# Performance work log

Hardware: AMD Instinct MI355X
Metric: run time of the kernel (lower is better)

Reference implementation:

```python
"""Hybrid streaming encoder step, YOCO-style dual path.

Layers 0..N_A-1: RMSNorm -> multi-scale retention (RetNet, chunkwise-recurrent, per-token causal) -> residual,
                 RMSNorm -> SwiGLU -> residual.
After layer N_A-1 the residual stream is RMSNorm-ed once and projected to ONE shared K/V (grouped, 4 kv heads)
and per-head log-forget values log f = log_sigmoid(w_f.x + b_f).
Layers N_A..DEPTH-1: RMSNorm -> query proj -> forgetting attention (FoX) over the shared K/V with logit bias
                 F[t]-F[s] (F = cumsum log f), per-token causal, 128-query blocks -> residual; RMSNorm -> SwiGLU -> residual.
Final RMSNorm.

Inputs:
  x_prompt   (BATCH, SEQ, D_MODEL)        first SEQ frames of BATCH new streams (positions 0..SEQ-1)
  x_sample   (DEC_BATCH, DEC_SEQ, D_MODEL) next frames of running streams (positions PAST_LEN..)
  state_ret  (N_A, DEC_BATCH, RET_HEADS, RET_DK, RET_DV)   retention state per A layer
  cache_k    (DEC_BATCH, PAST_LEN, FOX_KV_HEADS, FOX_HD)   shared keys
  cache_v    (DEC_BATCH, PAST_LEN, FOX_KV_HEADS, FOX_HD)   shared values
  cache_logf (DEC_BATCH, PAST_LEN, FOX_HEADS)              shared per-row log-forget values
  then weights.
Output tuple:
  (y_prompt (BATCH,SEQ,D), y_sample (DEC_BATCH,DEC_SEQ,D),
   ret_state_prompt (N_A,BATCH,H,DK,DV), k_prompt (BATCH,SEQ,KVH,HD), v_prompt (BATCH,SEQ,KVH,HD),
   logf_prompt (BATCH,SEQ,FOX_HEADS),
   ret_state_sample (N_A,DEC_BATCH,H,DK,DV), k_sample (DEC_BATCH,DEC_SEQ,KVH,HD), v_sample (DEC_BATCH,DEC_SEQ,KVH,HD),
   logf_sample (DEC_BATCH,DEC_SEQ,FOX_HEADS))
"""
import jax, jax.numpy as jnp
from jax import lax

D_MODEL = 2048
BATCH = 4
SEQ = 8192
DEPTH = 2
DEC_BATCH = 8
DEC_SEQ = 32
PAST_LEN = 1024

CHUNK = 64
N_A = DEPTH // 2
N_B = DEPTH - N_A
RET_HEADS = 8
RET_DK = D_MODEL // RET_HEADS
RET_DV = 2 * D_MODEL // RET_HEADS
RET_QK = RET_HEADS * RET_DK
RET_V = RET_HEADS * RET_DV
ROPE_BASE = 10000.0
FOX_HEADS = 16
FOX_HD = D_MODEL // FOX_HEADS
FOX_KV_HEADS = 4
FOX_GROUP = FOX_HEADS // FOX_KV_HEADS
Q_BLOCK = 128
D_FF = -(-8 * D_MODEL // (3 * 256)) * 256
NORM_EPS = 1e-6
GN_EPS = 1e-5


F32 = jnp.float32


def _rmsnorm(x, g):
    x32 = x.astype(F32)
    y = x32 * lax.rsqrt(jnp.mean(x32 * x32, axis=-1, keepdims=True) + NORM_EPS)
    return (y * g.astype(F32)).astype(x.dtype)


def _swiglu(xn, wg, wu, wd):
    return (jax.nn.silu(xn @ wg) * (xn @ wu)) @ wd


def _rope(x, pos):
    half = x.shape[-1] // 2
    inv = ROPE_BASE ** (-jnp.arange(half, dtype=F32) / half)
    ang = pos.astype(F32)[:, None] * inv[None, :]
    cos = jnp.cos(ang)[None, :, None, :]
    sin = jnp.sin(ang)[None, :, None, :]
    x1, x2 = x[..., :half], x[..., half:]
    return jnp.concatenate([x1 * cos - x2 * sin, x1 * sin + x2 * cos], axis=-1)


def _log_gamma():
    return jnp.log(1.0 - jnp.exp2(-5.0 - jnp.arange(RET_HEADS, dtype=F32)))


def _ret_chunk(S, q, k, v, lg):
    c = q.shape[1]
    idx = jnp.arange(c, dtype=F32)
    diff = idx[:, None] - idx[None, :]
    dmask = jnp.where(diff >= 0, jnp.exp(lg[:, None, None] * jnp.maximum(diff, 0.0)), 0.0)
    scores = jnp.einsum('blhd,bmhd->bhlm', q, k) * dmask[None]
    inner = jnp.einsum('bhlm,bmhe->blhe', scores, v)
    cross = jnp.einsum('blhd,bhde->blhe', q, S) * jnp.exp(lg[None, :] * (idx[:, None] + 1.0))[None, :, :, None]
    kw = jnp.exp(lg[None, :] * (c - 1.0 - idx)[:, None])
    S_new = jnp.exp(lg * c)[None, :, None, None] * S + jnp.einsum('blhd,blhe->bhde', k * kw[None, :, :, None], v)
    return S_new, inner + cross


def _retention(xn, S0, pos, w_in, w_o):
    B, L, _ = xn.shape
    proj = xn @ w_in
    q, k, v, g = jnp.split(proj, [RET_QK, 2 * RET_QK, 2 * RET_QK + RET_V], axis=-1)
    q = _rope(q.reshape(B, L, RET_HEADS, RET_DK).astype(F32), pos)
    k = _rope(k.reshape(B, L, RET_HEADS, RET_DK).astype(F32), pos) * (RET_DK ** -0.5)
    v = v.reshape(B, L, RET_HEADS, RET_DV).astype(F32)
    c = min(CHUNK, L)
    n = L // c
    def to_chunks(t):
        return t.reshape(B, n, c, *t.shape[2:]).swapaxes(0, 1)
    lg = _log_gamma()
    S_fin, o = lax.scan(lambda S, xs: _ret_chunk(S, xs[0], xs[1], xs[2], lg), S0.astype(F32),
                        (to_chunks(q), to_chunks(k), to_chunks(v)))
    o = o.swapaxes(0, 1).reshape(B, L, RET_HEADS, RET_DV)
    mu = jnp.mean(o, axis=-1, keepdims=True)
    var = jnp.mean(jnp.square(o - mu), axis=-1, keepdims=True)
    o = (o - mu) * lax.rsqrt(var + GN_EPS)
    o = o.reshape(B, L, RET_V) * jax.nn.silu(g.astype(F32))
    return o.astype(xn.dtype) @ w_o, S_fin


def _shared_kv(h, norm_kv, w_k, w_v, w_f, b_f):
    B, L, _ = h.shape
    hn = _rmsnorm(h, norm_kv)
    k = (hn @ w_k).reshape(B, L, FOX_KV_HEADS, FOX_HD)
    v = (hn @ w_v).reshape(B, L, FOX_KV_HEADS, FOX_HD)
    logf = jax.nn.log_sigmoid((hn @ w_f).astype(F32) + b_f.astype(F32))
    return k, v, logf


def _fox_block(q, fq, qpos, k, v, fk, kpos):
    s = jnp.einsum('bqkgd,bskd->bkgqs', q, k).astype(F32) * (FOX_HD ** -0.5)
    s = s + jnp.transpose(fq, (0, 2, 3, 1))[..., None] - jnp.transpose(fk, (0, 2, 3, 1))[..., None, :]
    mask = kpos[None, :] <= qpos[:, None]
    p = jax.nn.softmax(jnp.where(mask, s, -jnp.inf), axis=-1)
    return jnp.einsum('bkgqs,bskd->bqkgd', p.astype(v.dtype), v)


def _fox(xn, k, v, F, q_start, w_q, w_o):
    B, Lq, _ = xn.shape
    Lk = k.shape[1]
    q = (xn @ w_q).reshape(B, Lq, FOX_KV_HEADS, FOX_GROUP, FOX_HD)
    Fk = F.reshape(B, Lk, FOX_KV_HEADS, FOX_GROUP)
    Fq = Fk[:, q_start:]
    kpos = jnp.arange(Lk)
    qpos = q_start + jnp.arange(Lq)
    qblk = min(Q_BLOCK, Lq)
    nb = Lq // qblk
    def blocks(t):
        return t.reshape(B, nb, qblk, *t.shape[2:]).swapaxes(0, 1)
    o = lax.map(lambda a: _fox_block(a[0], a[1], a[2], k, v, Fk, kpos),
                (blocks(q), blocks(Fq), qpos.reshape(nb, qblk)))
    o = o.swapaxes(0, 1).reshape(B, Lq, FOX_HEADS * FOX_HD)
    return o @ w_o


def setup_inputs(seed: int = 0) -> dict:
    key = jax.random.key(seed)
    ks = jax.random.split(key, 24)
    def w(k, shape, fan_in):
        return jax.random.normal(k, shape, F32) * (fan_in ** -0.5)
    def gain(k, shape):
        return 1.0 + 0.02 * jax.random.normal(k, shape, F32)
    return {
        'x_prompt': jax.random.normal(ks[0], (BATCH, SEQ, D_MODEL), F32),
        'x_sample': jax.random.normal(ks[1], (DEC_BATCH, DEC_SEQ, D_MODEL), F32),
        'state_ret': 0.5 * jax.random.normal(ks[2], (N_A, DEC_BATCH, RET_HEADS, RET_DK, RET_DV), F32),
        'cache_k': jax.random.normal(ks[3], (DEC_BATCH, PAST_LEN, FOX_KV_HEADS, FOX_HD), F32),
        'cache_v': jax.random.normal(ks[4], (DEC_BATCH, PAST_LEN, FOX_KV_HEADS, FOX_HD), F32),
        'cache_logf': jax.nn.log_sigmoid(4.0 + jax.random.normal(ks[5], (DEC_BATCH, PAST_LEN, FOX_HEADS), F32)),
        'norm_mix': gain(ks[6], (DEPTH, D_MODEL)),
        'norm_ffn': gain(ks[7], (DEPTH, D_MODEL)),
        'norm_kv': gain(ks[8], (D_MODEL,)),
        'norm_final': gain(ks[9], (D_MODEL,)),
        'w_ret_in': w(ks[10], (N_A, D_MODEL, 2 * RET_QK + 2 * RET_V), D_MODEL),
        'w_ret_o': w(ks[11], (N_A, RET_V, D_MODEL), RET_V),
        'w_kv_k': w(ks[12], (D_MODEL, FOX_KV_HEADS * FOX_HD), D_MODEL),
        'w_kv_v': w(ks[13], (D_MODEL, FOX_KV_HEADS * FOX_HD), D_MODEL),
        'w_kv_f': w(ks[14], (D_MODEL, FOX_HEADS), D_MODEL),
        'b_kv_f': jnp.linspace(1.0, 6.0, FOX_HEADS, dtype=F32) + 0.1 * jax.random.normal(ks[15], (FOX_HEADS,), F32),
        'w_fox_q': w(ks[16], (N_B, D_MODEL, FOX_HEADS * FOX_HD), D_MODEL),
        'w_fox_o': w(ks[17], (N_B, FOX_HEADS * FOX_HD, D_MODEL), FOX_HEADS * FOX_HD),
        'w_ffn_gate': w(ks[18], (DEPTH, D_MODEL, D_FF), D_MODEL),
        'w_ffn_up': w(ks[19], (DEPTH, D_MODEL, D_FF), D_MODEL),
        'w_ffn_down': w(ks[20], (DEPTH, D_FF, D_MODEL), D_FF),
    }


def reference(x_prompt, x_sample, state_ret, cache_k, cache_v, cache_logf, norm_mix, norm_ffn, norm_kv,
              norm_final, w_ret_in, w_ret_o, w_kv_k, w_kv_v, w_kv_f, b_kv_f, w_fox_q, w_fox_o,
              w_ffn_gate, w_ffn_up, w_ffn_down):
    Bp, Lp, _ = x_prompt.shape
    Ls = x_sample.shape[1]
    past = cache_k.shape[1]
    pos_p = jnp.arange(Lp)
    pos_s = past + jnp.arange(Ls)
    hp, hs = x_prompt, x_sample
    S_p_list, S_s_list = [], []
    for layer in range(DEPTH):
        if layer < N_A:
            S0p = jnp.zeros((Bp, RET_HEADS, RET_DK, RET_DV), F32)
            yp, Sp = _retention(_rmsnorm(hp, norm_mix[layer]), S0p, pos_p, w_ret_in[layer], w_ret_o[layer])
            ys, Ss = _retention(_rmsnorm(hs, norm_mix[layer]), state_ret[layer], pos_s, w_ret_in[layer], w_ret_o[layer])
            S_p_list.append(Sp)
            S_s_list.append(Ss)
        else:
            if layer == N_A:
                k_p, v_p, lf_p = _shared_kv(hp, norm_kv, w_kv_k, w_kv_v, w_kv_f, b_kv_f)
                k_s, v_s, lf_s = _shared_kv(hs, norm_kv, w_kv_k, w_kv_v, w_kv_f, b_kv_f)
                F_p = jnp.cumsum(lf_p, axis=1)
                k_all = jnp.concatenate([cache_k.astype(k_s.dtype), k_s], axis=1)
                v_all = jnp.concatenate([cache_v.astype(v_s.dtype), v_s], axis=1)
                F_s = jnp.cumsum(jnp.concatenate([cache_logf.astype(F32), lf_s], axis=1), axis=1)
            j = layer - N_A
            yp = _fox(_rmsnorm(hp, norm_mix[layer]), k_p, v_p, F_p, 0, w_fox_q[j], w_fox_o[j])
            ys = _fox(_rmsnorm(hs, norm_mix[layer]), k_all, v_all, F_s, past, w_fox_q[j], w_fox_o[j])
        hp = hp + yp
        hs = hs + ys
        hp = hp + _swiglu(_rmsnorm(hp, norm_ffn[layer]), w_ffn_gate[layer], w_ffn_up[layer], w_ffn_down[layer])
        hs = hs + _swiglu(_rmsnorm(hs, norm_ffn[layer]), w_ffn_gate[layer], w_ffn_up[layer], w_ffn_down[layer])
    y_prompt = _rmsnorm(hp, norm_final)
    y_sample = _rmsnorm(hs, norm_final)
    ret_state_prompt = jnp.stack(S_p_list, axis=0)
    ret_state_sample = jnp.stack(S_s_list, axis=0)
    return (y_prompt, y_sample, ret_state_prompt, k_p, v_p, lf_p, ret_state_sample, k_s, v_s, lf_s)
```

## Files before the change

### kernel.hip

```cpp
#include <hip/hip_runtime.h>
#include <hip/hip_cooperative_groups.h>
#include <cstdio>
#include <cstdint>
namespace cg = cooperative_groups;
__device__ __forceinline__ int opaque_tid() { int t = threadIdx.x; asm volatile("" : "+v"(t)); return t; }
namespace pg8 {
#define PG8_LAS __attribute__((address_space(3)))
typedef unsigned short bf16_t;
typedef short bf16x8 __attribute__((ext_vector_type(8)));
typedef float f32x4 __attribute__((ext_vector_type(4)));
typedef unsigned u32x4 __attribute__((ext_vector_type(4)));
constexpr int BM = 256, BK = 64, HALF = 128, HTB = HALF * BK * 2  , STAGE_BYTES = 8 * HTB, NXCD = 8, WGM = 4;

__host__ __device__ __forceinline__ int lds_byte(int r, int c) { const int st = (r >> 4) * 2 + (c >> 5), rr = r & 15, cc = c & 31, ob = rr * 64 + cc * 2; return st * 1024 + (ob ^ (((ob >> 9) & 1) << 5)); }
__host__ __device__ __forceinline__ void stage_rc(int b, int& R, int& C) { const int st = b / 1024, sb = b % 1024, swz = sb ^ (((sb >> 9) & 1) << 5); R = (st >> 1) * 16 + swz / 64; C = (st & 1) * 32 + (swz % 64) / 2; }
__host__ __device__ __forceinline__ int perm32(int rho) { const int n = rho >> 4, i = rho & 15; return 8 * (i >> 2) + 4 * n + (i & 3); }

struct Unit { int pm, pn; };
struct Gemm { const bf16_t* A; const bf16_t* Bt; int M, N, K, lda; };

struct StaticOrder {
    int nM, nN, nwg, G, c;
    __host__ __device__ void init(int M, int N, int G_, int c_) { nM = M / BM; nN = N / BM; nwg = nM * nN; G = G_; c = c_; }
    __host__ __device__ bool next(int i, Unit& u) const {
// ... 107 lines not shown
                for (int m = 0; m < 4; ++m)
#pragma unroll
                    for (int n = 0; n < 2; ++n) acc[a][b][m][n] = (f32x4){0.f, 0.f, 0.f, 0.f};
        cur = nxt; cA = nA; cB = nB; ++ui;
        if constexpr (ALIGN_EPI) { if (wr == 1) PG8_BAR; }
    }
    PG8_WAIT_V(0);
    if constexpr (!ALIGN_EPI) { if (wr == 0) PG8_BAR; }
    PG8_BAR;
    if constexpr (Epi::AFTER_DRAIN) { E.fused(acc, cur, wr, wc, fr, fq, lds, wid, lane); S.done(cur); }
#undef PG8_SA
#undef PG8_SB
#undef PG8_STAGE
#undef PG8_LDA
#undef PG8_LDB
#undef PG8_MMA
#undef PG8_WAIT_V
#undef PG8_WAIT_L
#undef PG8_BAR
#undef PG8_SCHED
}
}
constexpr int DM = 2048, TP = 32768, TSMP = 256, TALL = 33024, SEQ = 8192, NPROJ = 12288, DFF = 5632, PASTL = 1024, LKS = 1056;
#define GAS __attribute__((address_space(1)))
#define LAS __attribute__((address_space(3)))
typedef unsigned short bf16_t;
typedef float f32x4 __attribute__((ext_vector_type(4)));
typedef unsigned u32x4 __attribute__((ext_vector_type(4)));
typedef unsigned u32x2 __attribute__((ext_vector_type(2)));
typedef short bf16x8 __attribute__((ext_vector_type(8)));
typedef short s16x4 __attribute__((ext_vector_type(4)));

namespace pg8 {
__device__ __forceinline__ float silu_f(float g) { return g * __builtin_amdgcn_rcpf(1.0f + __builtin_amdgcn_exp2f(-1.4426950408889634f * g)); }
struct EpiBf16P {
    static constexpr bool PERM = true, AFTER_DRAIN = false;
    bf16_t* O; int ldc;
    __device__ __forceinline__ void operator()(const f32x4 (&acc)[2][2][4][2], const Unit& u, int wr, int wc, int fr, int fq) const {
        const int row0 = u.pm * BM + wr * 64 + fr, col0 = u.pn * BM + wc * 32 + 8 * fq;
#pragma unroll
        for (int ai = 0; ai < 2; ++ai)
#pragma unroll
            for (int m = 0; m < 4; ++m) { bf16_t* rowp = O + (size_t)(row0 + ai * HALF + m * 16) * ldc + col0;
#pragma unroll
                for (int bj = 0; bj < 2; ++bj) { const f32x4 v0 = acc[ai][bj][m][0], v1 = acc[ai][bj][m][1];
                    u32x4 w; w.x = cvt_pk_bf16(v0[0], v0[1]); w.y = cvt_pk_bf16(v0[2], v0[3]); w.z = cvt_pk_bf16(v1[0], v1[1]); w.w = cvt_pk_bf16(v1[2], v1[3]);
                    *(u32x4*)(rowp + bj * HALF) = w; } }
    }
};
struct EpiRetIn {
    static constexpr bool PERM = true, AFTER_DRAIN = false;
    bf16_t* O; const float* cosT; const float* sinT;
    __device__ __forceinline__ void operator()(const f32x4 (&acc)[2][2][4][2], const Unit& u, int wr, int wc, int fr, int fq) const {
        const int row0 = u.pm * BM + wr * 64 + fr, cl = wc * 32 + 8 * fq;
        bf16_t* obase = O + (size_t)u.pn * BM + cl;
        if (u.pn < 16) {
            const bool isk = u.pn >= 8; const int h = u.pn & 7;
            const float lg2 = __log2f(1.0f - exp2f(-5.0f - (float)h));
#pragma unroll
            for (int ai = 0; ai < 2; ++ai) {
                f32x4 cs[4][4]; float scv[4];
#pragma unroll
                for (int m = 0; m < 4; ++m) {
                    const int row = row0 + ai * HALF + m * 16; int pos, l;
                    if (row < TP) { pos = row & (SEQ - 1); l = row & 63; } else { const int s = (row - TP) & 31; pos = PASTL + s; l = s; }
                    scv[m] = isk ? exp2f(-lg2 * (float)l) * 0.0625f : exp2f(lg2 * (float)l);
                    const float* cp = cosT + (size_t)pos * 128 + cl; const float* sp = sinT + (size_t)pos * 128 + cl;
                    cs[m][0] = *(const f32x4*)cp; cs[m][1] = *(const f32x4*)(cp + 4); cs[m][2] = *(const f32x4*)sp; cs[m][3] = *(const f32x4*)(sp + 4); }
#pragma unroll
                for (int m = 0; m < 4; ++m) {
                    const int row = row0 + ai * HALF + m * 16; const float sc = scv[m];
                    const f32x4 c0 = cs[m][0], c1 = cs[m][1], s0 = cs[m][2], s1 = cs[m][3];
                    const f32x4 x1a = acc[ai][0][m][0], x1b = acc[ai][0][m][1], x2a = acc[ai][1][m][0], x2b = acc[ai][1][m][1];
                    const f32x4 o1a = (x1a * c0 - x2a * s0) * sc, o1b = (x1b * c1 - x2b * s1) * sc, o2a = (x1a * s0 + x2a * c0) * sc, o2b = (x1b * s1 + x2b * c1) * sc;
                    bf16_t* rowp = obase + (size_t)row * NPROJ;
                    u32x4 w; w.x = cvt_pk_bf16(o1a[0], o1a[1]); w.y = cvt_pk_bf16(o1a[2], o1a[3]); w.z = cvt_pk_bf16(o1b[0], o1b[1]); w.w = cvt_pk_bf16(o1b[2], o1b[3]);
                    *(u32x4*)rowp = w;
                    w.x = cvt_pk_bf16(o2a[0], o2a[1]); w.y = cvt_pk_bf16(o2a[2], o2a[3]); w.z = cvt_pk_bf16(o2b[0], o2b[1]); w.w = cvt_pk_bf16(o2b[2], o2b[3]);
                    *(u32x4*)(rowp + HALF) = w; }
                asm volatile("" ::: "memory"); }
        } else {
#pragma unroll
            for (int ai = 0; ai < 2; ++ai)
#pragma unroll
                for (int m = 0; m < 4; ++m) { bf16_t* rowp = obase + (size_t)(row0 + ai * HALF + m * 16) * NPROJ;
#pragma unroll
                    for (int bj = 0; bj < 2; ++bj) { const f32x4 v0 = acc[ai][bj][m][0], v1 = acc[ai][bj][m][1];
                        u32x4 w; w.x = cvt_pk_bf16(v0[0], v0[1]); w.y = cvt_pk_bf16(v0[2], v0[3]); w.z = cvt_pk_bf16(v1[0], v1[1]); w.w = cvt_pk_bf16(v1[2], v1[3]);
                        *(u32x4*)(rowp + bj * HALF) = w; } }
        }
    }
};
struct EpiRes {
    static constexpr bool PERM = false, AFTER_DRAIN = false;
    const float* baseP; const float* baseS; float* out; bf16_t* hb; float* ssq;
    __device__ __forceinline__ void operator()(const f32x4 (&acc)[2][2][4][2], const Unit& u, int wr, int wc, int fr, int fq) const {
        const int row0 = u.pm * BM + wr * 64 + fr, col0 = u.pn * BM + wc * 32 + 4 * fq;
#pragma unroll
        for (int ai = 0; ai < 2; ++ai) {
            f32x4 bv[4][2][2];
#pragma unroll
            for (int m = 0; m < 4; ++m) { const int row = row0 + ai * HALF + m * 16;
                const float* b = (row < TP ? baseP + (size_t)row * DM : baseS + (size_t)(row - TP) * DM) + col0;
#pragma unroll
                for (int bj = 0; bj < 2; ++bj)
#pragma unroll
                    for (int n = 0; n < 2; ++n) bv[m][bj][n] = *(const f32x4*)(b + bj * HALF + n * 16); }
#pragma unroll
// ... 401 lines not shown
#pragma unroll
    for (int j = 0; j < 8; ++j) { const f32x4 ga = ((const f32x4*)g1)[64 * j + lane]; const f32x4 y = v[j] * rs;
        if (MODE == 2) { ((f32x4*)of)[64 * j + lane] = y * ga; }
        else { u32x2 w; w.x = pk2(y.x * ga.x, y.y * ga.y); w.y = pk2(y.z * ga.z, y.w * ga.w); ((u32x2*)o1)[64 * j + lane] = w;
            if (MODE == 1) { const f32x4 gb = ((const f32x4*)g2)[64 * j + lane]; u32x2 w2; w2.x = pk2(y.x * gb.x, y.y * gb.y); w2.y = pk2(y.z * gb.z, y.w * gb.w); ((u32x2*)o2)[64 * j + lane] = w2; } } }
}

namespace ret {
constexpr int KOFF = 0, STOFF = 32768, VOFF = 65536, POFF = 74752, VS = 144;
typedef short v4i16_t __attribute__((ext_vector_type(4)));
__device__ __forceinline__ bf16x8 frag_rm(const LAS char* base, int stride, int i0, int k0, int fr, int fq) { return *(const LAS bf16x8*)(base + (i0 + fr) * stride + (k0 + 8 * fq) * 2); }
__device__ __forceinline__ bf16x8 frag_sw(const LAS char* base, int i0, int k0, int fr, int fq) { return *(const LAS bf16x8*)(base + (i0 + fr) * 512 + ((((k0 >> 3) + fq) ^ fr) << 4)); }
__device__ __forceinline__ s16x4 tr4(const LAS char* p) { return __builtin_bit_cast(s16x4, __builtin_amdgcn_ds_read_tr16_b64_v4i16((LAS v4i16_t*)p)); }
__device__ __forceinline__ bf16x8 frag_tr(const LAS char* base, int stride, int k0, int i0, int fr, int fq) {
    const LAS char* p = base + (k0 + 8 * fq + (fr >> 2)) * stride + (i0 + 4 * (fr & 3)) * 2;
    const s16x4 a = tr4(p), b = tr4(p + 4 * stride);
    return (bf16x8){a[0], a[1], a[2], a[3], b[0], b[1], b[2], b[3]};
}
__device__ __forceinline__ bf16x8 frag_tr_sw(const LAS char* base, int k0, int i0, int fr, int fq) {
    const int m = k0 + 8 * fq + (fr >> 2), d = i0 + 4 * (fr & 3);
    const s16x4 a = tr4(base + m * 512 + ((((d >> 3) ^ (m & 15))) << 4) + (d & 7) * 2), b = tr4(base + (m + 4) * 512 + ((((d >> 3) ^ ((m + 4) & 15))) << 4) + (d & 7) * 2);
    return (bf16x8){a[0], a[1], a[2], a[3], b[0], b[1], b[2], b[3]};
}
#define MFMA16(X, Y, C) __builtin_amdgcn_mfma_f32_16x16x32_bf16(X, Y, C, 0, 0, 0)
__device__ __forceinline__ void ret_item(LAS char* lds, const bf16_t* pin, bf16_t* pout  , int nchunks, int c, int h, int es, const float* S0, float* Sout) {
    const int tid = opaque_tid(), wid = __builtin_amdgcn_readfirstlane(tid >> 6), lane = tid & 63, fr = lane & 15, fq = lane >> 4, lt = wid >> 1, half = wid & 1;
    const float lg2 = __log2f(1.0f - exp2f(-5.0f - (float)h)), gam = exp2f(lg2), gc1 = exp2f(lg2 * (float)(c - 1));
    f32x4 accT[8];
    const int eT = 16 * lt + fr;
#pragma unroll
    for (int i = 0; i < 8; ++i) { const int d0 = 16 * (8 * half + i) + 4 * fq;
#pragma unroll
        for (int r = 0; r < 4; ++r) accT[i][r] = S0 ? S0[(size_t)(d0 + r) * 512 + es * 64 + eT] : 0.f;
        u32x2 w; w.x = pk2(accT[i][0], accT[i][1]); w.y = pk2(accT[i][2], accT[i][3]); *(LAS u32x2*)(lds + STOFF + eT * 512 + (((d0 >> 3) ^ fr) << 4) + (d0 & 7) * 2) = w; }
    u32x4 rk[4], rv; bf16x8 yq[8];
    const bf16_t* gq = pin + h * 256 + (size_t)eT * NPROJ + 8 * fq; const bf16_t* gk = pin + 2048 + h * 256; const bf16_t* gv = pin + 4096 + h * 512 + es * 64;
    const bool qok = eT < c;
#define RET_LOADQ(n) do { _Pragma("unroll") for (int ks = 0; ks < 8; ++ks) yq[ks] = qok ? *(const bf16x8*)(gq + (size_t)(n) * 64 * NPROJ + 32 * ks) : (bf16x8){0, 0, 0, 0, 0, 0, 0, 0}; } while (0)
#define RET_LOAD(n) do { _Pragma("unroll") for (int i = 0; i < 4; ++i) { const int p = tid + 512 * i, row = p >> 5, ch = p & 31; \
            if (row < c) rk[i] = *(const u32x4*)(gk + (size_t)((n) * 64 + row) * NPROJ + ch * 8); else rk[i] = (u32x4){0u, 0u, 0u, 0u}; } \
        { const int row = tid >> 3, ch = tid & 7; if (row < c) rv = *(const u32x4*)(gv + (size_t)((n) * 64 + row) * NPROJ + ch * 8); else rv = (u32x4){0u, 0u, 0u, 0u}; } } while (0)
    RET_LOAD(0); RET_LOADQ(0);
    for (int n = 0; n < nchunks; ++n) {
#pragma unroll
        for (int i = 0; i < 4; ++i) { const int p = tid + 512 * i, row = p >> 5, ch = p & 31; *(LAS u32x4*)(lds + KOFF + row * 512 + ((ch ^ (row & 15)) << 4)) = rk[i]; }
        *(LAS u32x4*)(lds + VOFF + (tid >> 3) * VS + (tid & 7) * 16) = rv;
        if (n + 1 < nchunks) RET_LOAD(n + 1);
        __syncthreads();
        f32x4 accS[2], accC[2];
#pragma unroll
        for (int j = 0; j < 2; ++j) { accS[j] = (f32x4){0.f, 0.f, 0.f, 0.f}; accC[j] = (f32x4){0.f, 0.f, 0.f, 0.f}; }
#pragma unroll
        for (int ks = 0; ks < 8; ++ks) { const int k0 = 32 * ks;
#pragma unroll
            for (int j = 0; j < 2; ++j) { const bf16x8 xk = frag_sw(lds + KOFF, 16 * (2 * half + j), k0, fr, fq); accS[j] = MFMA16(xk, yq[ks], accS[j]); }
#pragma unroll
            for (int j = 0; j < 2; ++j) { const bf16x8 xs = frag_sw(lds + STOFF, 16 * (2 * half + j), k0, fr, fq); accC[j] = MFMA16(xs, yq[ks], accC[j]); } }
        if (n + 1 < nchunks) RET_LOADQ(n + 1);
        const int lrow = eT;
#pragma unroll
        for (int j = 0; j < 2; ++j) { const int m0 = 16 * (2 * half + j) + 4 * fq; f32x4 sv = accS[j];
#pragma unroll
            for (int r = 0; r < 4; ++r) sv[r] = (m0 + r <= lrow) ? sv[r] : 0.f;
            u32x2 w; w.x = pk2(sv[0], sv[1]); w.y = pk2(sv[2], sv[3]); *(LAS u32x2*)(lds + POFF + lrow * VS + m0 * 2) = w; }
        __syncthreads();
        f32x4 accO[2];
#pragma unroll
        for (int j = 0; j < 2; ++j) accO[j] = accC[j] * gam;
#pragma unroll
        for (int ks = 0; ks < 2; ++ks) { const int k0 = 32 * ks;
            const bf16x8 yp = frag_rm(lds + POFF, VS, 16 * lt, k0, fr, fq);
#pragma unroll
            for (int j = 0; j < 2; ++j) { const bf16x8 xv = frag_tr(lds + VOFF, VS, k0, 16 * (2 * half + j), fr, fq); accO[j] = MFMA16(xv, yp, accO[j]); } }
        if (lrow < c) {
#pragma unroll
            for (int j = 0; j < 2; ++j) { u32x2 w; w.x = pk2(accO[j][0], accO[j][1]); w.y = pk2(accO[j][2], accO[j][3]);
                *(u32x2*)(pout + (size_t)(n * 64 + lrow) * 4096 + h * 512 + es * 64 + 16 * (2 * half + j) + 4 * fq) = w; } }
#pragma unroll
        for (int i = 0; i < 8; ++i) accT[i] = accT[i] * gam;
#pragma unroll
        for (int ks = 0; ks < 2; ++ks) { const int k0 = 32 * ks;
            const bf16x8 yv = frag_tr(lds + VOFF, VS, k0, 16 * lt, fr, fq);
#pragma unroll
            for (int i = 0; i < 8; ++i) { const bf16x8 xk = frag_tr_sw(lds + KOFF, k0, 16 * (8 * half + i), fr, fq); accT[i] = MFMA16(xk, yv, accT[i]); } }
#pragma unroll
        for (int i = 0; i < 8; ++i) { accT[i] = accT[i] * gc1; const int d0 = 16 * (8 * half + i) + 4 * fq;
            u32x2 w; w.x = pk2(accT[i][0], accT[i][1]); w.y = pk2(accT[i][2], accT[i][3]); *(LAS u32x2*)(lds + STOFF + eT * 512 + (((d0 >> 3) ^ fr) << 4) + (d0 & 7) * 2) = w; }
        __syncthreads();
    }
#undef RET_LOAD
#undef RET_LOADQ
#pragma unroll
    for (int i = 0; i < 8; ++i) { const int d0 = 16 * (8 * half + i) + 4 * fq;
#pragma unroll
        for (int r = 0; r < 4; ++r) Sout[(size_t)(d0 + r) * 512 + es * 64 + eT] = accT[i][r]; }
}
}
__device__ __forceinline__ void sample_attn(LAS char* lds, const bf16_t* QBp, const bf16_t* KALL, const bf16_t* VALL, const float* FS, bf16_t* AO) {
    const int tid = opaque_tid(), wid = __builtin_amdgcn_readfirstlane(tid >> 6), lane = tid & 63;
    LAS float* qf = (LAS float*)(lds + wid * 5120); LAS float* pf = qf + 128;
    const int gw = blockIdx.x * NWAVES + wid, NGW = gridDim.x * NWAVES;
    for (int item = gw; item < 8 * 16 * 32; item += NGW) {
        const int b = item >> 9, h = (item >> 5) & 15, qi = item & 31, kvh = h >> 2, qpos = PASTL + qi, row = TP + b * 32 + qi;
        const bf16_t* q = QBp + (size_t)row * DM + h * 128;
        qf[lane] = bf2f(q[lane]); qf[lane + 64] = bf2f(q[lane + 64]);
        asm volatile("s_waitcnt lgkmcnt(0)" ::: "memory");
        const float* F = FS + (size_t)(b * 16 + h) * LKS; const float Fq = F[qpos];
        const bf16_t* Kb = KALL + (size_t)b * LKS * 512 + kvh * 128; const bf16_t* Vb = VALL + (size_t)b * LKS * 512 + kvh * 128;
        float mx = -1e30f;
#pragma unroll 1
        for (int t = 0; t < 17; ++t) { const int j = lane + 64 * t; float s = -__builtin_inff();
// ... 82 lines not shown
        unsigned nloc = b.st[0], nx = b.st[1];
        if (nloc == 0u) { xcd_barrier_complete(bar, b.x, nloc, nx); b.st[0] = nloc; b.st[1] = nx; }
        const unsigned old = xb_add(&bar[XB_XSUB(b.x)], 1u);
        const unsigned gen = old / nloc;
        if (old + 1u == (gen + 1u) * nloc) {
            __builtin_amdgcn_fence(__ATOMIC_RELEASE, "agent");
            asm volatile("s_waitcnt vmcnt(0)" ::: "memory");
            const unsigned og = xb_add(&bar[XB_TOP], 1u);
            const unsigned tg = og / nx;
            if (og + 1u == (tg + 1u) * nx) xb_add(&bar[XB_TOPGEN], 1u);
            else XB_SPIN(xb_ld(&bar[XB_TOPGEN]) == tg, bar);
            __builtin_amdgcn_fence(__ATOMIC_ACQUIRE, "agent");
            xb_add(&bar[XB_XGEN(b.x)], 1u);
            asm volatile("s_waitcnt vmcnt(0)" ::: "memory");
        } else {
            XB_SPIN(xb_ld(&bar[XB_XGEN(b.x)]) == gen, bar);
            __builtin_amdgcn_fence(__ATOMIC_ACQUIRE, "agent");
            asm volatile("s_waitcnt vmcnt(0)" ::: "memory");
        }
    }
    __syncthreads();
}

#define KARG(i) ((unsigned char*)(((const volatile __attribute__((address_space(4))) unsigned long long*)__builtin_amdgcn_kernarg_segment_ptr())[i]))
#define INF(i) ((const float*)KARG(i))
#define OUTP ((float*)KARG(21))
#define WSP (KARG(22))
#define BIGP (KARG(22) + WS_BIG)
#define PH_IDS const int tid = opaque_tid(), lane = tid & 63, wave = __builtin_amdgcn_readfirstlane(tid >> 6); const int G = gridDim.x, gw = blockIdx.x * NWAVES + wave, NGW = G * NWAVES; const size_t gt = (size_t)blockIdx.x * 512 + tid, NGT = (size_t)G * 512; (void)lane; (void)gw; (void)NGW; (void)gt; (void)NGT

__device__ __forceinline__ void ph_prologue(LAS unsigned char* lds) {
    PH_IDS; unsigned char* ws = WSP;
    bf16_t* WIN = (bf16_t*)(ws + WS_WIN); bf16_t* WKVF = (bf16_t*)(ws + WS_WKVF);
    LAS float* scr = (LAS float*)(lds + wave * 16384);
    constexpr int I0 = 32 * 384;
    for (int it = gw; it < I0; it += NGW) tr_plain(INF(10), DM, NPROJ, WIN, 0, scr, it, lane);
    { const float* wf = INF(14); const float* nkv = INF(8);
      for (size_t i = gt; i < (size_t)256 * DM; i += NGT) { const int r = (int)(i >> 11), k = (int)(i & 2047); WKVF[(size_t)(1024 + r) * DM + k] = r < 16 ? (bf16_t)(pk2(wf[k * 16 + r] * nkv[k], 0.f) & 0xffffu) : (bf16_t)0; }
      float* ssq = (float*)(ws + WS_SSQ); for (size_t i = gt; i < (size_t)3 * TALL; i += NGT) ssq[i] = 0.f; }
    { float* COS = (float*)(ws + WS_COS); float* SIN = (float*)(ws + WS_SIN);
      for (size_t i = gt; i < (size_t)SEQ * 128; i += NGT) { const int pos = (int)(i >> 7), d = (int)(i & 127);
        const float inv = exp2f(-(float)d * (13.287712379549449f / 128.f));
        const double rev = (double)pos * (double)inv * 0.15915494309189535; const float fr = (float)(rev - __builtin_floor(rev));
        COS[i] = __builtin_amdgcn_cosf(fr); SIN[i] = __builtin_amdgcn_sinf(fr); } }
    { const float* x_p = INF(0); const float* x_s = INF(1); const float* nm = INF(6); bf16_t* XN0 = (bf16_t*)OUTP;
      for (int m = gw; m < TALL; m += NGW) rms_row<0>(m < TP ? x_p + (size_t)m * DM : x_s + (size_t)(m - TP) * DM, nm, XN0 + (size_t)m * DM, nullptr, nullptr, nullptr, lane); }
}
// ... 16 lines not shown
            if (r < ID) { tr_plain(INF(20), DFF, DM, WDN0, 0, scr, r, lane); continue; } r -= ID;
            if (r < IQ) { tr_plain(INF(16), DM, DM, WKVF, 1280, scr, r, lane, INF(6) + DM); continue; } r -= IQ;
            if (r < IK) { tr_plain(INF(12), DM, 512, WKVF, 0, scr, r, lane, INF(8)); continue; } r -= IK;
            if (r < IK) { tr_plain(INF(13), DM, 512, WKVF, 512, scr, r, lane, INF(8)); continue; } r -= IK;
            if (r < IQ) { tr_plain(INF(17), DM, DM, WO, 0, scr, r, lane); continue; } r -= IQ;
            tr_gu(INF(18) + (size_t)DM * DFF, WGU1, 0, scr, r, lane, INF(7) + DM); }
    } else if (JOB == 3) {
        bf16_t* WGU1 = (bf16_t*)(ws + WS_WGU1);
        for (int it = gw; it < IG; it += NGW) tr_gu(INF(19) + (size_t)DM * DFF, WGU1, 1, scr, it, lane, INF(7) + DM);
    } else {
        bf16_t* WDN1 = (bf16_t*)(ws + WS_WDN1);
        for (int it = gw; it < ID; it += NGW) tr_plain(INF(20) + (size_t)DFF * DM, DFF, DM, WDN1, 0, scr, it, lane);
    }
}
__device__ __forceinline__ void ph_retin(LAS unsigned char* lds) {
    unsigned char* ws = WSP;
    pg8::Gemm g{(const bf16_t*)OUTP, (const bf16_t*)(ws + WS_WIN), TALL, NPROJ, DM, DM}; pg8::StaticOrder S; S.init(TALL, NPROJ, (int)gridDim.x, (int)blockIdx.x);
    pg8::EpiRetIn E{(bf16_t*)(ws + WS_BIG), (const float*)(ws + WS_COS), (const float*)(ws + WS_SIN)};
    pg8::gemm_phase<pg8::EpiRetIn, pg8::StaticOrder, true, true>(lds, g, S, E);
}
__device__ __forceinline__ void ph_retention(LAS unsigned char* lds) {
    const int G = gridDim.x;
    for (int it = blockIdx.x; it < 256; it += G) { const int bh = (it & 7) * 4 + (it >> 6), es = (it >> 3) & 7, b = bh >> 3, h = bh & 7;
        ret::ret_item((LAS char*)lds, (const bf16_t*)BIGP + (size_t)b * SEQ * NPROJ, (bf16_t*)OUTP + (size_t)b * SEQ * 4096, 128, 64, h, es, nullptr, OUTP + OUT_SP + (size_t)(b * 8 + h) * 256 * 512); }
    for (int it = blockIdx.x; it < 512; it += G) { const int bh = (it & 7) * 8 + (it >> 6), es = (it >> 3) & 7, b = bh >> 3, h = bh & 7;
        ret::ret_item((LAS char*)lds, (const bf16_t*)BIGP + (size_t)(TP + b * 32) * NPROJ, (bf16_t*)OUTP + (size_t)(TP + b * 32) * 4096, 1, 32, h, es, INF(2) + (size_t)(b * 8 + h) * 256 * 512, OUTP + OUT_SS + (size_t)(b * 8 + h) * 256 * 512); }
}
__device__ __forceinline__ void ph_groupnorm() {
    PH_IDS; bf16_t* PROJ = (bf16_t*)BIGP; const bf16_t* OB = (const bf16_t*)OUTP;
    for (int it0 = gw * 4; it0 < TALL * 8; it0 += NGW * 4) {
        u32x4 ovv[4], gvv[4];
#pragma unroll
        for (int q = 0; q < 4; ++q) { const int it = it0 + q, row = it >> 3, h = it & 7;
            ovv[q] = *(const u32x4*)(OB + (size_t)row * 4096 + h * 512 + lane * 8); gvv[q] = *(const u32x4*)(PROJ + (size_t)row * NPROJ + 8192 + h * 512 + lane * 8); }
#pragma unroll
        for (int q = 0; q < 4; ++q) { const int it = it0 + q, row = it >> 3, h = it & 7; const u32x4 ov = ovv[q], gv = gvv[q];
            bf16_t* op = PROJ + (size_t)row * NPROJ + 4096 + h * 512 + lane * 8;
            float o[8], g[8]; const unsigned ow[4] = {ov.x, ov.y, ov.z, ov.w}, gwd[4] = {gv.x, gv.y, gv.z, gv.w};
#pragma unroll
            for (int j = 0; j < 4; ++j) { o[2 * j] = __uint_as_float(ow[j] << 16); o[2 * j + 1] = __uint_as_float(ow[j] & 0xffff0000u); g[2 * j] = __uint_as_float(gwd[j] << 16); g[2 * j + 1] = __uint_as_float(gwd[j] & 0xffff0000u); }
            float s = 0.f;
#pragma unroll
            for (int j = 0; j < 8; ++j) s += o[j];
            const float mu = wave_sum(s) * (1.f / 512.f); float qq = 0.f;
#pragma unroll
            for (int j = 0; j < 8; ++j) { o[j] -= mu; qq += o[j] * o[j]; }
            const float rstd = 1.0f / sqrtf(wave_sum(qq) * (1.f / 512.f) + 1e-5f);
#pragma unroll
            for (int j = 0; j < 8; ++j) o[j] = o[j] * rstd * pg8::silu_f(g[j]);
            u32x4 w; w.x = pk2(o[0], o[1]); w.y = pk2(o[2], o[3]); w.z = pk2(o[4], o[5]); w.w = pk2(o[6], o[7]); *(u32x4*)op = w; } }
}
template <bool FIRST, int MROWS = TALL> __device__ __forceinline__ void ph_res_gemm(LAS unsigned char* lds, unsigned char* a_ptr, size_t w_off, int K, int lda, bf16_t* hb, int ssq_idx) {
    unsigned char* ws = WSP; float* Hres = OUTP + OUT_Y;
    pg8::Gemm g{(const bf16_t*)a_ptr, (const bf16_t*)(ws + w_off), MROWS, DM, K, lda}; pg8::StaticOrder S; S.init(MROWS, DM, (int)gridDim.x, (int)blockIdx.x);
    pg8::EpiRes E{FIRST ? INF(0) : Hres, FIRST ? INF(1) : Hres + (size_t)TP * DM, Hres, hb, ssq_idx >= 0 ? (float*)(ws + WS_SSQ) + (size_t)ssq_idx * TALL : nullptr};
    pg8::gemm_phase<pg8::EpiRes, pg8::StaticOrder, true, true>(lds, g, S, E);
}
template <bool FIRST = false> __device__ __forceinline__ void ph_sample_res(const unsigned char* a_ptr, int lda, size_t w_off, int K, bf16_t* hb, int ssq_idx) {
    const int tid = opaque_tid(), lane = tid & 63, wave = __builtin_amdgcn_readfirstlane(tid >> 6), fr = lane & 15, fq = lane >> 4;
    unsigned char* ws = WSP; float* Hs = OUTP + OUT_Y + (size_t)TP * DM;
// ... 70 lines not shown
    unsigned char* ws = WSP; unsigned char* big = ws + WS_BIG;
    sample_attn((LAS char*)lds, (const bf16_t*)(big + BIG_ACT), (const bf16_t*)(big + BIG_KALL), (const bf16_t*)(big + BIG_VALL), (const float*)(ws + WS_FS), (bf16_t*)(big + BIG_XN));
}
__device__ __forceinline__ void ph_gateup(LAS unsigned char* lds, const unsigned char* a_ptr, size_t w_off, int ssq_idx) {
    unsigned char* ws = WSP; unsigned char* big = ws + WS_BIG;
    pg8::Gemm g{(const bf16_t*)a_ptr, (const bf16_t*)(ws + w_off), TALL, 2 * DFF, DM, DM}; pg8::StaticOrder S; S.init(TALL, 2 * DFF, (int)gridDim.x, (int)blockIdx.x);
    pg8::EpiSwiglu E{(bf16_t*)(big + BIG_ACT), (const float*)(ws + WS_SSQ) + (size_t)ssq_idx * TALL};
    pg8::gemm_phase<pg8::EpiSwiglu, pg8::StaticOrder, true, true>(lds, g, S, E);
}

__global__ void __launch_bounds__(NWAVES * 64, 2) yoco_fwd(Params P) {
    extern __shared__ __attribute__((aligned(16))) unsigned char lds_raw[];
    cg::grid_group grid = cg::this_grid();
    LAS unsigned char* lds = (LAS unsigned char*)lds_raw;
    volatile LAS unsigned* bst = (volatile LAS unsigned*)(lds + 148480);
    if (opaque_tid() < 2) bst[opaque_tid()] = 0u;
    __syncthreads();
    const XcdBarrier xbar = xcd_barrier_post((unsigned*)(WSP + WS_BAR), bst);
#define GSYNC() xcd_barrier(xbar)
    ph_prologue(lds);                                                                                   grid.sync();
    ph_retin(lds); ph_conv<1>(lds);                                                                                      GSYNC();
    ph_retention(lds);                                                                                  GSYNC();
    ph_groupnorm();                                                                                     GSYNC();
    ph_res_gemm<true, TP>(lds, BIGP + 4096 * 2, WS_WRO, 4096, NPROJ, (bf16_t*)(OUTP + OUT_KP), 0); ph_sample_res<true>(BIGP + ((size_t)TP * NPROJ + 4096) * 2, NPROJ, WS_WRO, 4096, (bf16_t*)(OUTP + OUT_KP), 0);   GSYNC();
    ph_gateup(lds, (const unsigned char*)(OUTP + OUT_KP), WS_WGU0, 0); ph_conv<2>(lds);                                  GSYNC();
    ph_res_gemm<false, TP>(lds, BIGP + BIG_ACT, WS_WDN0, DFF, DFF, (bf16_t*)(BIGP + BIG_XN), 1); ph_sample_res(BIGP + BIG_ACT + (size_t)TP * DFF * 2, DFF, WS_WDN0, DFF, (bf16_t*)(BIGP + BIG_XN), 1); ph_cache_cvt();   GSYNC();
    ph_kvfq(lds); ph_conv<3>(lds);                                                                                       GSYNC();
    ph_cumsum(lds);                                                                                     GSYNC();
    ph_attn(lds_raw); __syncthreads(); ph_sattn(lds);                                                   GSYNC();
    ph_res_gemm<false, TP>(lds, BIGP + BIG_XN, WS_WO, DM, DM, (bf16_t*)(BIGP + BIG_HKV), 2); ph_sample_res(BIGP + BIG_XN + (size_t)TP * DM * 2, DM, WS_WO, DM, (bf16_t*)(BIGP + BIG_HKV), 2);   GSYNC();
    ph_gateup(lds, BIGP + BIG_HKV, WS_WGU1, 2); ph_conv<4>(lds);                                                         GSYNC();
    ph_res_gemm<false, TP>(lds, BIGP + BIG_ACT, WS_WDN1, DFF, DFF, nullptr, -1); ph_sample_res(BIGP + BIG_ACT + (size_t)TP * DFF * 2, DFF, WS_WDN1, DFF, nullptr, -1);   GSYNC();
    ph_rms<2>(INF(9), 0, nullptr, 0);
}

extern "C" void kernel_launch(void* const* d_in, const int* in_sizes, int n_in, void* d_out, int out_size, void* d_ws, size_t ws_size, hipStream_t stream) {
    static int grid = 0;
    if (grid == 0) {
        if (n_in != 21 || ws_size < WS_END) { fprintf(stderr, "kernel_launch: unexpected n_in %d / ws_size %zu (need %zu)\n", n_in, ws_size, (size_t)WS_END); grid = -1; return; }
        int dev = 0, cus = 0, per_cu = 0;
        (void)hipGetDevice(&dev); (void)hipDeviceGetAttribute(&cus, hipDeviceAttributeMultiprocessorCount, dev);
        if (hipFuncSetAttribute((const void*)yoco_fwd, hipFuncAttributeMaxDynamicSharedMemorySize, LDS_BYTES) != hipSuccess) { fprintf(stderr, "kernel_launch: hipFuncSetAttribute failed\n"); grid = -1; return; }
        if (hipOccupancyMaxActiveBlocksPerMultiprocessor(&per_cu, (const void*)yoco_fwd, NWAVES * 64, LDS_BYTES) != hipSuccess || per_cu < 1) { fprintf(stderr, "kernel_launch: occupancy query says %d\n", per_cu); per_cu = 1; }
        (void)hipGetLastError();
        grid = cus > 0 ? cus : 256;
    }
    if (grid < 0) return;
// ... 9 lines not shown
```

Measured before the change: 9.791 ms.

## Store retention Q/K/V projections head-major and batch LDS fragment loads before MFMAs

The retention-input epilogue now writes Q, K and V into separate head-major buffers (a contiguous row block per head) and the gate into its own buffer. Previously they were interleaved in a 12288-wide row. Retention reads per-head contiguous rows with small strides instead of NPROJ-strided rows, and its output is written head-major too. The MFMA loops are restructured to load all LDS fragments first, separated from the MFMAs by sched_barriers. __syncthreads is replaced by an explicit lgkmcnt wait plus s_barrier. The goal is better global memory locality in the retention phase and better overlap of LDS reads with MFMAs. The cost is more complex addressing in the groupnorm and epilogue phases.

```diff
diff --git a/kernel.hip b/kernel.hip
--- a/kernel.hip
+++ b/kernel.hip
@@ -153,6 +153,8 @@
 }
 }
 constexpr int DM = 2048, TP = 32768, TSMP = 256, TALL = 33024, SEQ = 8192, NPROJ = 12288, DFF = 5632, PASTL = 1024, LKS = 1056;
+constexpr size_t PJ_Q = 0, PJ_K = (size_t)TALL * 2048, PJ_V = (size_t)TALL * 4096, PJ_G = (size_t)TALL * 8192;
+__device__ __forceinline__ size_t hrow(int row, int h) { return row < TP ? ((size_t)((row >> 13) * 8 + h) << 13) + (row & 8191) : (size_t)262144 + (size_t)((((row - TP) >> 5) * 8 + h) << 5) + ((row - TP) & 31); }
 #define GAS __attribute__((address_space(1)))
 #define LAS __attribute__((address_space(3)))
 typedef unsigned short bf16_t;
@@ -184,7 +186,6 @@
     bf16_t* O; const float* cosT; const float* sinT;
     __device__ __forceinline__ void operator()(const f32x4 (&acc)[2][2][4][2], const Unit& u, int wr, int wc, int fr, int fq) const {
         const int row0 = u.pm * BM + wr * 64 + fr, cl = wc * 32 + 8 * fq;
-        bf16_t* obase = O + (size_t)u.pn * BM + cl;
         if (u.pn < 16) {
             const bool isk = u.pn >= 8; const int h = u.pn & 7;
             const float lg2 = __log2f(1.0f - exp2f(-5.0f - (float)h));
@@ -204,17 +205,19 @@
                     const f32x4 c0 = cs[m][0], c1 = cs[m][1], s0 = cs[m][2], s1 = cs[m][3];
                     const f32x4 x1a = acc[ai][0][m][0], x1b = acc[ai][0][m][1], x2a = acc[ai][1][m][0], x2b = acc[ai][1][m][1];
                     const f32x4 o1a = (x1a * c0 - x2a * s0) * sc, o1b = (x1b * c1 - x2b * s1) * sc, o2a = (x1a * s0 + x2a * c0) * sc, o2b = (x1b * s1 + x2b * c1) * sc;
-                    bf16_t* rowp = obase + (size_t)row * NPROJ;
+                    bf16_t* rowp = O + (isk ? PJ_K : PJ_Q) + hrow(row, h) * 256 + cl;
                     u32x4 w; w.x = cvt_pk_bf16(o1a[0], o1a[1]); w.y = cvt_pk_bf16(o1a[2], o1a[3]); w.z = cvt_pk_bf16(o1b[0], o1b[1]); w.w = cvt_pk_bf16(o1b[2], o1b[3]);
                     *(u32x4*)rowp = w;
                     w.x = cvt_pk_bf16(o2a[0], o2a[1]); w.y = cvt_pk_bf16(o2a[2], o2a[3]); w.z = cvt_pk_bf16(o2b[0], o2b[1]); w.w = cvt_pk_bf16(o2b[2], o2b[3]);
                     *(u32x4*)(rowp + HALF) = w; }
                 asm volatile("" ::: "memory"); }
         } else {
+            const bool isv = u.pn < 32; const int hv = (u.pn - 16) >> 1, e0 = ((u.pn - 16) & 1) * 256 + cl;
 #pragma unroll
             for (int ai = 0; ai < 2; ++ai)
 #pragma unroll
-                for (int m = 0; m < 4; ++m) { bf16_t* rowp = obase + (size_t)(row0 + ai * HALF + m * 16) * NPROJ;
+                for (int m = 0; m < 4; ++m) { const int row = row0 + ai * HALF + m * 16;
+                    bf16_t* rowp = isv ? O + PJ_V + hrow(row, hv) * 512 + e0 : O + PJ_G + (size_t)row * 4096 + (u.pn - 32) * BM + cl;
 #pragma unroll
                     for (int bj = 0; bj < 2; ++bj) { const f32x4 v0 = acc[ai][bj][m][0], v1 = acc[ai][bj][m][1];
                         u32x4 w; w.x = cvt_pk_bf16(v0[0], v0[1]); w.y = cvt_pk_bf16(v0[2], v0[3]); w.z = cvt_pk_bf16(v1[0], v1[1]); w.w = cvt_pk_bf16(v1[2], v1[3]);
@@ -662,8 +665,9 @@
     const s16x4 a = tr4(base + m * 512 + ((((d >> 3) ^ (m & 15))) << 4) + (d & 7) * 2), b = tr4(base + (m + 4) * 512 + ((((d >> 3) ^ ((m + 4) & 15))) << 4) + (d & 7) * 2);
     return (bf16x8){a[0], a[1], a[2], a[3], b[0], b[1], b[2], b[3]};
 }
+#define RET_BAR() do { asm volatile("s_waitcnt lgkmcnt(0)" ::: "memory"); __builtin_amdgcn_s_barrier(); asm volatile("" ::: "memory"); } while (0)
 #define MFMA16(X, Y, C) __builtin_amdgcn_mfma_f32_16x16x32_bf16(X, Y, C, 0, 0, 0)
-__device__ __forceinline__ void ret_item(LAS char* lds, const bf16_t* pin, bf16_t* pout  , int nchunks, int c, int h, int es, const float* S0, float* Sout) {
+__device__ __forceinline__ void ret_item(LAS char* lds, const bf16_t* proj, size_t hr0  , bf16_t* oh  , int nchunks, int c, int h, int es, const float* S0, float* Sout) {
     const int tid = opaque_tid(), wid = __builtin_amdgcn_readfirstlane(tid >> 6), lane = tid & 63, fr = lane & 15, fq = lane >> 4, lt = wid >> 1, half = wid & 1;
     const float lg2 = __log2f(1.0f - exp2f(-5.0f - (float)h)), gam = exp2f(lg2), gc1 = exp2f(lg2 * (float)(c - 1));
     f32x4 accT[8];
@@ -674,28 +678,36 @@
         for (int r = 0; r < 4; ++r) accT[i][r] = S0 ? S0[(size_t)(d0 + r) * 512 + es * 64 + eT] : 0.f;
         u32x2 w; w.x = pk2(accT[i][0], accT[i][1]); w.y = pk2(accT[i][2], accT[i][3]); *(LAS u32x2*)(lds + STOFF + eT * 512 + (((d0 >> 3) ^ fr) << 4) + (d0 & 7) * 2) = w; }
     u32x4 rk[4], rv; bf16x8 yq[8];
-    const bf16_t* gq = pin + h * 256 + (size_t)eT * NPROJ + 8 * fq; const bf16_t* gk = pin + 2048 + h * 256; const bf16_t* gv = pin + 4096 + h * 512 + es * 64;
+    const bf16_t* gq = proj + PJ_Q + (hr0 + eT) * 256 + 8 * fq; const bf16_t* gk = proj + PJ_K + hr0 * 256; const bf16_t* gv = proj + PJ_V + hr0 * 512 + es * 64; bf16_t* pout = oh + hr0 * 512 + es * 64;
     const bool qok = eT < c;
-#define RET_LOADQ(n) do { _Pragma("unroll") for (int ks = 0; ks < 8; ++ks) yq[ks] = qok ? *(const bf16x8*)(gq + (size_t)(n) * 64 * NPROJ + 32 * ks) : (bf16x8){0, 0, 0, 0, 0, 0, 0, 0}; } while (0)
+#define RET_LOADQ(n) do { _Pragma("unroll") for (int ks = 0; ks < 8; ++ks) yq[ks] = qok ? *(const bf16x8*)(gq + (size_t)(n) * 64 * 256 + 32 * ks) : (bf16x8){0, 0, 0, 0, 0, 0, 0, 0}; } while (0)
 #define RET_LOAD(n) do { _Pragma("unroll") for (int i = 0; i < 4; ++i) { const int p = tid + 512 * i, row = p >> 5, ch = p & 31; \
-            if (row < c) rk[i] = *(const u32x4*)(gk + (size_t)((n) * 64 + row) * NPROJ + ch * 8); else rk[i] = (u32x4){0u, 0u, 0u, 0u}; } \
-        { const int row = tid >> 3, ch = tid & 7; if (row < c) rv = *(const u32x4*)(gv + (size_t)((n) * 64 + row) * NPROJ + ch * 8); else rv = (u32x4){0u, 0u, 0u, 0u}; } } while (0)
+            if (row < c) rk[i] = *(const u32x4*)(gk + (size_t)((n) * 64 + row) * 256 + ch * 8); else rk[i] = (u32x4){0u, 0u, 0u, 0u}; } \
+        { const int row = tid >> 3, ch = tid & 7; if (row < c) rv = *(const u32x4*)(gv + (size_t)((n) * 64 + row) * 512 + ch * 8); else rv = (u32x4){0u, 0u, 0u, 0u}; } } while (0)
     RET_LOAD(0); RET_LOADQ(0);
     for (int n = 0; n < nchunks; ++n) {
 #pragma unroll
         for (int i = 0; i < 4; ++i) { const int p = tid + 512 * i, row = p >> 5, ch = p & 31; *(LAS u32x4*)(lds + KOFF + row * 512 + ((ch ^ (row & 15)) << 4)) = rk[i]; }
         *(LAS u32x4*)(lds + VOFF + (tid >> 3) * VS + (tid & 7) * 16) = rv;
         if (n + 1 < nchunks) RET_LOAD(n + 1);
-        __syncthreads();
+        RET_BAR();
         f32x4 accS[2], accC[2];
 #pragma unroll
         for (int j = 0; j < 2; ++j) { accS[j] = (f32x4){0.f, 0.f, 0.f, 0.f}; accC[j] = (f32x4){0.f, 0.f, 0.f, 0.f}; }
 #pragma unroll
-        for (int ks = 0; ks < 8; ++ks) { const int k0 = 32 * ks;
-#pragma unroll
-            for (int j = 0; j < 2; ++j) { const bf16x8 xk = frag_sw(lds + KOFF, 16 * (2 * half + j), k0, fr, fq); accS[j] = MFMA16(xk, yq[ks], accS[j]); }
-#pragma unroll
-            for (int j = 0; j < 2; ++j) { const bf16x8 xs = frag_sw(lds + STOFF, 16 * (2 * half + j), k0, fr, fq); accC[j] = MFMA16(xs, yq[ks], accC[j]); } }
+        for (int kb = 0; kb < 8; kb += 2) {
+            bf16x8 xk[2][2], xs[2][2];
+#pragma unroll
+            for (int ks = 0; ks < 2; ++ks)
+#pragma unroll
+                for (int j = 0; j < 2; ++j) { xk[ks][j] = frag_sw(lds + KOFF, 16 * (2 * half + j), 32 * (kb + ks), fr, fq); xs[ks][j] = frag_sw(lds + STOFF, 16 * (2 * half + j), 32 * (kb + ks), fr, fq); }
+            __builtin_amdgcn_sched_barrier(0);
+#pragma unroll
+            for (int ks = 0; ks < 2; ++ks)
+#pragma unroll
+                for (int j = 0; j < 2; ++j) { accS[j] = MFMA16(xk[ks][j], yq[kb + ks], accS[j]); accC[j] = MFMA16(xs[ks][j], yq[kb + ks], accC[j]); }
+            __builtin_amdgcn_sched_barrier(0);
+        }
         if (n + 1 < nchunks) RET_LOADQ(n + 1);
         const int lrow = eT;
 #pragma unroll
@@ -703,7 +715,7 @@
 #pragma unroll
             for (int r = 0; r < 4; ++r) sv[r] = (m0 + r <= lrow) ? sv[r] : 0.f;
             u32x2 w; w.x = pk2(sv[0], sv[1]); w.y = pk2(sv[2], sv[3]); *(LAS u32x2*)(lds + POFF + lrow * VS + m0 * 2) = w; }
-        __syncthreads();
+        RET_BAR();
         f32x4 accO[2];
 #pragma unroll
         for (int j = 0; j < 2; ++j) accO[j] = accC[j] * gam;
@@ -715,18 +727,23 @@
         if (lrow < c) {
 #pragma unroll
             for (int j = 0; j < 2; ++j) { u32x2 w; w.x = pk2(accO[j][0], accO[j][1]); w.y = pk2(accO[j][2], accO[j][3]);
-                *(u32x2*)(pout + (size_t)(n * 64 + lrow) * 4096 + h * 512 + es * 64 + 16 * (2 * half + j) + 4 * fq) = w; } }
+                *(u32x2*)(pout + (size_t)(n * 64 + lrow) * 512 + 16 * (2 * half + j) + 4 * fq) = w; } }
 #pragma unroll
         for (int i = 0; i < 8; ++i) accT[i] = accT[i] * gam;
 #pragma unroll
-        for (int ks = 0; ks < 2; ++ks) { const int k0 = 32 * ks;
-            const bf16x8 yv = frag_tr(lds + VOFF, VS, k0, 16 * lt, fr, fq);
-#pragma unroll
-            for (int i = 0; i < 8; ++i) { const bf16x8 xk = frag_tr_sw(lds + KOFF, k0, 16 * (8 * half + i), fr, fq); accT[i] = MFMA16(xk, yv, accT[i]); } }
+        for (int ks = 0; ks < 2; ++ks) {
+            bf16x8 xk[8]; const bf16x8 yv = frag_tr(lds + VOFF, VS, 32 * ks, 16 * lt, fr, fq);
+#pragma unroll
+            for (int i = 0; i < 8; ++i) xk[i] = frag_tr_sw(lds + KOFF, 32 * ks, 16 * (8 * half + i), fr, fq);
+            __builtin_amdgcn_sched_barrier(0);
+#pragma unroll
+            for (int i = 0; i < 8; ++i) accT[i] = MFMA16(xk[i], yv, accT[i]);
+            __builtin_amdgcn_sched_barrier(0);
+        }
 #pragma unroll
         for (int i = 0; i < 8; ++i) { accT[i] = accT[i] * gc1; const int d0 = 16 * (8 * half + i) + 4 * fq;
             u32x2 w; w.x = pk2(accT[i][0], accT[i][1]); w.y = pk2(accT[i][2], accT[i][3]); *(LAS u32x2*)(lds + STOFF + eT * 512 + (((d0 >> 3) ^ fr) << 4) + (d0 & 7) * 2) = w; }
-        __syncthreads();
+        RET_BAR();
     }
 #undef RET_LOAD
 #undef RET_LOADQ
@@ -855,7 +872,7 @@
     __syncthreads();
 }
 
-#define KARG(i) ((unsigned char*)(((const volatile __attribute__((address_space(4))) unsigned long long*)__builtin_amdgcn_kernarg_segment_ptr())[i]))
+#define KARG(i) ((unsigned char*)(__attribute__((address_space(1))) unsigned char*)(((const volatile __attribute__((address_space(4))) unsigned long long*)__builtin_amdgcn_kernarg_segment_ptr())[i]))
 #define INF(i) ((const float*)KARG(i))
 #define OUTP ((float*)KARG(21))
 #define WSP (KARG(22))
@@ -918,9 +935,9 @@
 __device__ __forceinline__ void ph_retention(LAS unsigned char* lds) {
     const int G = gridDim.x;
     for (int it = blockIdx.x; it < 256; it += G) { const int bh = (it & 7) * 4 + (it >> 6), es = (it >> 3) & 7, b = bh >> 3, h = bh & 7;
-        ret::ret_item((LAS char*)lds, (const bf16_t*)BIGP + (size_t)b * SEQ * NPROJ, (bf16_t*)OUTP + (size_t)b * SEQ * 4096, 128, 64, h, es, nullptr, OUTP + OUT_SP + (size_t)(b * 8 + h) * 256 * 512); }
+        ret::ret_item((LAS char*)lds, (const bf16_t*)BIGP, (size_t)(b * 8 + h) * SEQ, (bf16_t*)OUTP, 128, 64, h, es, nullptr, OUTP + OUT_SP + (size_t)(b * 8 + h) * 256 * 512); }
     for (int it = blockIdx.x; it < 512; it += G) { const int bh = (it & 7) * 8 + (it >> 6), es = (it >> 3) & 7, b = bh >> 3, h = bh & 7;
-        ret::ret_item((LAS char*)lds, (const bf16_t*)BIGP + (size_t)(TP + b * 32) * NPROJ, (bf16_t*)OUTP + (size_t)(TP + b * 32) * 4096, 1, 32, h, es, INF(2) + (size_t)(b * 8 + h) * 256 * 512, OUTP + OUT_SS + (size_t)(b * 8 + h) * 256 * 512); }
+        ret::ret_item((LAS char*)lds, (const bf16_t*)BIGP, (size_t)262144 + (size_t)(b * 8 + h) * 32, (bf16_t*)OUTP, 1, 32, h, es, INF(2) + (size_t)(b * 8 + h) * 256 * 512, OUTP + OUT_SS + (size_t)(b * 8 + h) * 256 * 512); }
 }
 __device__ __forceinline__ void ph_groupnorm() {
     PH_IDS; bf16_t* PROJ = (bf16_t*)BIGP; const bf16_t* OB = (const bf16_t*)OUTP;
@@ -928,10 +945,10 @@
         u32x4 ovv[4], gvv[4];
 #pragma unroll
         for (int q = 0; q < 4; ++q) { const int it = it0 + q, row = it >> 3, h = it & 7;
-            ovv[q] = *(const u32x4*)(OB + (size_t)row * 4096 + h * 512 + lane * 8); gvv[q] = *(const u32x4*)(PROJ + (size_t)row * NPROJ + 8192 + h * 512 + lane * 8); }
+            ovv[q] = *(const u32x4*)(OB + hrow(row, h) * 512 + lane * 8); gvv[q] = *(const u32x4*)(PROJ + PJ_G + (size_t)row * 4096 + h * 512 + lane * 8); }
 #pragma unroll
         for (int q = 0; q < 4; ++q) { const int it = it0 + q, row = it >> 3, h = it & 7; const u32x4 ov = ovv[q], gv = gvv[q];
-            bf16_t* op = PROJ + (size_t)row * NPROJ + 4096 + h * 512 + lane * 8;
+            bf16_t* op = PROJ + PJ_G + (size_t)row * 4096 + h * 512 + lane * 8;
             float o[8], g[8]; const unsigned ow[4] = {ov.x, ov.y, ov.z, ov.w}, gwd[4] = {gv.x, gv.y, gv.z, gv.w};
 #pragma unroll
             for (int j = 0; j < 4; ++j) { o[2 * j] = __uint_as_float(ow[j] << 16); o[2 * j + 1] = __uint_as_float(ow[j] & 0xffff0000u); g[2 * j] = __uint_as_float(gwd[j] << 16); g[2 * j + 1] = __uint_as_float(gwd[j] & 0xffff0000u); }
@@ -1048,7 +1065,7 @@
     ph_retin(lds); ph_conv<1>(lds);                                                                                      GSYNC();
     ph_retention(lds);                                                                                  GSYNC();
     ph_groupnorm();                                                                                     GSYNC();
-    ph_res_gemm<true, TP>(lds, BIGP + 4096 * 2, WS_WRO, 4096, NPROJ, (bf16_t*)(OUTP + OUT_KP), 0); ph_sample_res<true>(BIGP + ((size_t)TP * NPROJ + 4096) * 2, NPROJ, WS_WRO, 4096, (bf16_t*)(OUTP + OUT_KP), 0);   GSYNC();
+    ph_res_gemm<true, TP>(lds, BIGP + PJ_G * 2, WS_WRO, 4096, 4096, (bf16_t*)(OUTP + OUT_KP), 0); ph_sample_res<true>(BIGP + (PJ_G + (size_t)TP * 4096) * 2, 4096, WS_WRO, 4096, (bf16_t*)(OUTP + OUT_KP), 0);   GSYNC();
     ph_gateup(lds, (const unsigned char*)(OUTP + OUT_KP), WS_WGU0, 0); ph_conv<2>(lds);                                  GSYNC();
     ph_res_gemm<false, TP>(lds, BIGP + BIG_ACT, WS_WDN0, DFF, DFF, (bf16_t*)(BIGP + BIG_XN), 1); ph_sample_res(BIGP + BIG_ACT + (size_t)TP * DFF * 2, DFF, WS_WDN0, DFF, (bf16_t*)(BIGP + BIG_XN), 1); ph_cache_cvt();   GSYNC();
     ph_kvfq(lds); ph_conv<3>(lds);                                                                                       GSYNC();
```

Result: no change. 9.767 ms (-0.2%).
